# Performance work log

Measured on AMD Instinct MI355X. Metric: run time of the kernel, lower is better.

## Reference

```python
import math
import jax
import jax.numpy as jnp
from jax import lax
import numpy as np

D_MODEL = 4096
BATCH = 4
SEQ = 4096
DEPTH = 2

CTX_LEN = 256
GRID_W = 64
MIX_WIDTH = D_MODEL
BRANCH_W = MIX_WIDTH // 4
CHUNK = 64
EPS = 1e-6
F32 = jnp.float32

A_HEAD_DIM = 128
A_HEADS = BRANCH_W // A_HEAD_DIM
A_MIN_FORGET = 1e-6
B_HEADS = 4
B_KEY_W = BRANCH_W // 2
B_DK = B_KEY_W // B_HEADS
B_DV = BRANCH_W // B_HEADS
B_GATE_RANK = 16
B_GATE_NORM = 16.0
C_GROUP = 16
C_GROUPS = BRANCH_W // C_GROUP
C_STATE = 64
C_MAX_RE = -1e-4
DT_MIN = 1e-3
DT_MAX = 1e-1
D_HEADS = 4
D_KEY_W = BRANCH_W // 2
D_DK = D_KEY_W // D_HEADS
D_DV = BRANCH_W // D_HEADS
ROPE_BASE = 10000.0

IN_SPLITS = (
    BRANCH_W, BRANCH_W, BRANCH_W, BRANCH_W, BRANCH_W,
    B_KEY_W, B_KEY_W, BRANCH_W, B_GATE_RANK, B_GATE_RANK, BRANCH_W,
    BRANCH_W, BRANCH_W,
    D_KEY_W, D_KEY_W, BRANCH_W, BRANCH_W,
)
IN_WIDTH = sum(IN_SPLITS)


def rms_norm(x, g):
    xf = x.astype(F32)
    y = xf * lax.rsqrt(jnp.mean(xf * xf, axis=-1, keepdims=True) + EPS)
    return (y * g.astype(F32)).astype(x.dtype)


def head_layer_norm(x, g):
    xf = x.astype(F32)
    mu = jnp.mean(xf, axis=-1, keepdims=True)
    var = jnp.mean(jnp.square(xf - mu), axis=-1, keepdims=True)
    return ((xf - mu) * lax.rsqrt(var + EPS) * g.astype(F32)).astype(x.dtype)


def seg_flip(z, n_ctx):
    return jnp.concatenate([jnp.flip(z[:, :n_ctx], axis=1), jnp.flip(z[:, n_ctx:], axis=1)], axis=1)


def to_chunks(a):
    bsz, l = a.shape[:2]
    return jnp.moveaxis(a.reshape(bsz, l // CHUNK, CHUNK, *a.shape[2:]), 1, 0)


def from_chunks(a):
    a = jnp.moveaxis(a, 0, 1)
    return a.reshape(a.shape[0], -1, *a.shape[3:])


def split_columns(proj):
    offsets = np.cumsum(IN_SPLITS)[:-1].tolist()
    return jnp.split(proj, offsets, axis=-1)


def axial_rope(rows, n_ctx):
    quarter = D_DK // 4
    freqs = ROPE_BASE ** (-jnp.arange(quarter, dtype=F32) / quarter)
    t = jnp.arange(rows * GRID_W)
    r = (t // GRID_W).astype(F32)
    col = (t % GRID_W).astype(F32)
    ang = jnp.concatenate([r[:, None] * freqs, col[:, None] * freqs], axis=-1)
    ang = jnp.concatenate([jnp.zeros((n_ctx, D_DK // 2), F32), ang], axis=0)
    return jnp.cos(ang), jnp.sin(ang)


def apply_rope(x, cos, sin):
    half = x.shape[-1] // 2
    x1 = x[..., :half].astype(F32)
    x2 = x[..., half:].astype(F32)
    cs = cos[None, :, None, :]
    sn = sin[None, :, None, :]
    return jnp.concatenate([x1 * cs - x2 * sn, x1 * sn + x2 * cs], axis=-1).astype(x.dtype)


def gla_chunked(q, k, v, log_decay):
    bsz, _, h, dk = q.shape
    dv = v.shape[-1]
    lower = jnp.tril(jnp.ones((CHUNK, CHUNK), dtype=bool))[None, :, :, None, None]

    def step(state, inp):
        qi, ki, vi, gi = inp
        qi = qi.astype(F32)
        ki = ki.astype(F32)
        vi = vi.astype(F32)
        b = jnp.cumsum(gi, axis=1)
        diff = jnp.where(lower, b[:, :, None] - b[:, None, :], 0.0)
        rel = jnp.where(lower, jnp.exp(diff), 0.0)
        scores = jnp.einsum('bihd,bjhd,bijhd->bhij', qi, ki, rel)
        b_last = b[:, -1]
        o = (jnp.einsum('bhij,bjhe->bihe', scores, vi)
             + jnp.einsum('bihd,bhde->bihe', qi * jnp.exp(b), state))
        state = (state * jnp.exp(b_last)[..., None]
                 + jnp.einsum('bjhd,bjhe->bhde', ki * jnp.exp(b_last[:, None] - b), vi))
        return state, o

    s0 = jnp.zeros((bsz, h, dk, dv), F32)
    _, o = lax.scan(step, s0, (to_chunks(q), to_chunks(k), to_chunks(v), to_chunks(log_decay.astype(F32))))
    return from_chunks(o).astype(v.dtype)


def retention_chunked(q, k, v, log_gamma):
    bsz, _, h, dk = q.shape
    dv = v.shape[-1]
    pos = jnp.arange(CHUNK, dtype=F32)
    lg = log_gamma.astype(F32)
    rel = pos[:, None] - pos[None, :]
    dmat = jnp.where(rel[None] >= 0, jnp.exp(lg[:, None, None] * jnp.maximum(rel, 0.0)[None]), 0.0)
    xi = jnp.exp(lg[None, :] * (pos[:, None] + 1.0))[None, :, :, None]
    zeta = jnp.exp(lg[None, :] * (CHUNK - 1.0 - pos[:, None]))[None, :, :, None]
    chunk_decay = jnp.exp(lg * CHUNK)[None, :, None, None]

    def step(state, inp):
        qi, ki, vi = inp
        qi = qi.astype(F32)
        ki = ki.astype(F32)
        vi = vi.astype(F32)
        scores = jnp.einsum('bihd,bjhd->bhij', qi, ki) * dmat[None]
        o = (jnp.einsum('bhij,bjhe->bihe', scores, vi)
             + jnp.einsum('bihd,bhde->bihe', qi, state) * xi)
        state = state * chunk_decay + jnp.einsum('bjhd,bjhe->bhde', ki * zeta, vi)
        return state, o

    s0 = jnp.zeros((bsz, h, dk, dv), F32)
    _, o = lax.scan(step, s0, (to_chunks(q), to_chunks(k), to_chunks(v)))
    return from_chunks(o).astype(v.dtype)


def s5_scan(u, lam_re, lam_im, log_dt, b_re, b_im, c_re, c_im):
    lam = lax.complex(jnp.minimum(lam_re.astype(F32), C_MAX_RE), lam_im.astype(F32))
    dt = jnp.exp(log_dt.astype(F32))[:, None]
    lam_bar = jnp.exp(lam * dt)
    b_bar = ((lam_bar - 1.0) / lam)[..., None] * lax.complex(b_re.astype(F32), b_im.astype(F32))
    bu = jnp.einsum('gph,blgh->blgp', b_bar, u.astype(F32).astype(jnp.complex64))
    a = jnp.broadcast_to(lam_bar, bu.shape)

    def combine(e1, e2):
        a1, b1 = e1
        a2, b2 = e2
        return a1 * a2, a2 * b1 + b2

    _, states = lax.associative_scan(combine, (a, bu), axis=1)
    c_mat = lax.complex(c_re.astype(F32), c_im.astype(F32))
    return jnp.einsum('ghp,blgp->blgh', c_mat, states).real


def hgrn2_branch(q, f_fwd, f_bwd, i, gate, lower_bound, norm_g, n_ctx):
    bsz, l, _ = q.shape

    def heads(a):
        return a.reshape(bsz, l, A_HEADS, A_HEAD_DIM)

    qh, ih = heads(q), heads(i)

    def direction(qd, zd, idd, lb):
        lb = lb.reshape(A_HEADS, A_HEAD_DIM).astype(F32)
        z = heads(zd).astype(F32)
        f = lb + (1.0 - lb) * jax.nn.sigmoid(z)
        log_f = jnp.log(jnp.maximum(f, A_MIN_FORGET))
        key = (1.0 - lb) * jax.nn.sigmoid(-z)
        return gla_chunked(qd, key.astype(qd.dtype), idd, log_f)

    o_f = direction(qh, f_fwd, ih, lower_bound[0])
    o_b = seg_flip(direction(seg_flip(qh, n_ctx), seg_flip(f_bwd, n_ctx), seg_flip(ih, n_ctx), lower_bound[1]), n_ctx)
    o = rms_norm(o_f + o_b, norm_g).reshape(bsz, l, BRANCH_W)
    return o * jax.nn.silu(gate)


def gla_branch(q, k, v, lr_fwd, lr_bwd, gate, w_gk, b_gk, norm_g, n_ctx):
    bsz, l, _ = q.shape
    qh = q.reshape(bsz, l, B_HEADS, B_DK) * (B_DK ** -0.5)
    kh = k.reshape(bsz, l, B_HEADS, B_DK)
    vh = v.reshape(bsz, l, B_HEADS, B_DV)

    def log_decay(lr, w, b):
        g = jax.nn.log_sigmoid((lr @ w + b).astype(F32)) / B_GATE_NORM
        return g.reshape(bsz, l, B_HEADS, B_DK)

    o_f = gla_chunked(qh, kh, vh, log_decay(lr_fwd, w_gk[0], b_gk[0]))
    o_b = seg_flip(gla_chunked(seg_flip(qh, n_ctx), seg_flip(kh, n_ctx), seg_flip(vh, n_ctx),
                               log_decay(seg_flip(lr_bwd, n_ctx), w_gk[1], b_gk[1])), n_ctx)
    o = rms_norm(o_f + o_b, norm_g).reshape(bsz, l, BRANCH_W)
    return o * jax.nn.silu(gate)


def s5_branch(u, gate, lam_re, lam_im, log_dt, b_re, b_im, c_re, c_im, d, w_glu, b_glu, n_ctx):
    bsz, l, _ = u.shape
    ug = u.reshape(bsz, l, C_GROUPS, C_GROUP)
    y_f = s5_scan(ug, lam_re[0], lam_im[0], log_dt[0], b_re[0], b_im[0], c_re[0], c_im[0])
    y_b = seg_flip(s5_scan(seg_flip(ug, n_ctx), lam_re[1], lam_im[1], log_dt[1],
                           b_re[1], b_im[1], c_re[1], c_im[1]), n_ctx)
    y = (y_f + y_b + d.astype(F32) * ug.astype(F32)).reshape(bsz, l, BRANCH_W).astype(u.dtype)
    z = jax.nn.gelu(y)
    out = z * jax.nn.sigmoid(z @ w_glu + b_glu)
    return out * jax.nn.silu(gate)


def retention_branch(q, k, v, gate, log_gamma, norm_g, cos, sin, n_ctx):
    bsz, l, _ = q.shape
    qh = apply_rope(q.reshape(bsz, l, D_HEADS, D_DK), cos, sin) * (D_DK ** -0.5)
    kh = apply_rope(k.reshape(bsz, l, D_HEADS, D_DK), cos, sin)
    vh = v.reshape(bsz, l, D_HEADS, D_DV)
    o_f = retention_chunked(qh, kh, vh, log_gamma[0])
    o_b = seg_flip(retention_chunked(seg_flip(qh, n_ctx), seg_flip(kh, n_ctx), seg_flip(vh, n_ctx), log_gamma[1]), n_ctx)
    o = head_layer_norm(o_f + o_b, norm_g).reshape(bsz, l, BRANCH_W)
    return o * jax.nn.silu(gate)


def setup_inputs(seed: int = 0) -> dict:
    key = jax.random.key(seed)
    ks = jax.random.split(key, 27)

    def nrm(k, shape, scale):
        return jax.random.normal(k, shape, F32) * scale

    n_idx = jnp.arange(C_STATE, dtype=F32)
    gammas = 1.0 - 2.0 ** (-5.0 - jnp.arange(D_HEADS, dtype=F32))
    gamma_logit = jnp.log(gammas) - jnp.log1p(-gammas)
    return {
        'x': nrm(ks[0], (BATCH, SEQ, D_MODEL), 1.0),
        'c': nrm(ks[1], (BATCH, D_MODEL), 1.0),
        'ctx': nrm(ks[2], (BATCH, CTX_LEN, D_MODEL), 1.0),
        'c_ctx': nrm(ks[3], (D_MODEL,), 1.0),
        'norm_g': 1.0 + nrm(ks[4], (DEPTH, D_MODEL), 0.02),
        'w_ada': nrm(ks[5], (DEPTH, D_MODEL, 3 * D_MODEL), 0.5 * D_MODEL ** -0.5),
        'b_ada': nrm(ks[6], (DEPTH, 3 * D_MODEL), 0.02),
        'w_in': nrm(ks[7], (DEPTH, D_MODEL, IN_WIDTH), D_MODEL ** -0.5),
        'hgrn_lb_logits': nrm(ks[8], (DEPTH, 2, BRANCH_W), 0.1),
        'hgrn_norm_g': 1.0 + nrm(ks[9], (DEPTH, A_HEAD_DIM), 0.02),
        'gla_w_gk': nrm(ks[10], (DEPTH, 2, B_GATE_RANK, B_KEY_W), B_GATE_RANK ** -0.5),
        'gla_b_gk': nrm(ks[11], (DEPTH, 2, B_KEY_W), 0.1),
        'gla_norm_g': 1.0 + nrm(ks[12], (DEPTH, B_DV), 0.02),
        's5_lam_re': -0.5 + nrm(ks[13], (DEPTH, 2, C_GROUPS, C_STATE), 0.01),
        's5_lam_im': math.pi * n_idx + nrm(ks[14], (DEPTH, 2, C_GROUPS, C_STATE), 0.01),
        's5_log_dt': jax.random.uniform(ks[15], (DEPTH, 2, C_GROUPS), F32, math.log(DT_MIN), math.log(DT_MAX)),
        's5_b_re': nrm(ks[16], (DEPTH, 2, C_GROUPS, C_STATE, C_GROUP), (2 * C_GROUP) ** -0.5),
# ... rest of the reference not shown
```

## Files before the change

kernel.hip:

```cpp
#include <hip/hip_runtime.h>
#include <cstdio>
#include <cstdint>
#define ONE_LAUNCH 1
namespace pg8 {
#define PG8_LAS __attribute__((address_space(3)))
typedef unsigned short bf16_t;
typedef short bf16x8 __attribute__((ext_vector_type(8)));
typedef float f32x4 __attribute__((ext_vector_type(4)));
typedef unsigned u32x4 __attribute__((ext_vector_type(4)));
constexpr int BM = 256, BK = 64, HALF = 128, HTB = HALF * BK * 2  , STAGE_BYTES = 8 * HTB, NXCD = 8, WGM = 8;

__host__ __device__ __forceinline__ int lds_byte(int r, int c) { const int st = (r >> 4) * 2 + (c >> 5), rr = r & 15, cc = c & 31, ob = rr * 64 + cc * 2; return st * 1024 + (ob ^ (((ob >> 9) & 1) << 5)); }
__host__ __device__ __forceinline__ void stage_rc(int b, int& R, int& C) { const int st = b / 1024, sb = b % 1024, swz = sb ^ (((sb >> 9) & 1) << 5); R = (st >> 1) * 16 + swz / 64; C = (st & 1) * 32 + (swz % 64) / 2; }
__host__ __device__ __forceinline__ int perm32(int rho) { const int n = rho >> 4, i = rho & 15; return 8 * (i >> 2) + 4 * n + (i & 3); }

struct Unit { int pm, pn; };
struct Gemm { const bf16_t* A; const bf16_t* Bt; int ld, N, K; };

struct StaticOrder {
    int nM, nN, nwg, G, c;
    __host__ __device__ void init(int M, int N, int G_, int c_) { nM = M / BM; nN = N / BM; nwg = nM * nN; G = G_; c = c_; }
    __host__ __device__ bool next(int i, Unit& u) const {
        const long L = (long)i * G + c; if (L >= nwg) return false;
        int wgid = (int)L; { const int q = nwg / NXCD, r = nwg % NXCD, xcd = wgid % NXCD, off = wgid / NXCD; wgid = (xcd < r ? xcd * (q + 1) : r * (q + 1) + (xcd - r) * q) + off; }
// ... 200 lines not shown
            XB_SPIN(xb_ld(&bar[XB_XGEN(b.x)]) == gen, bar);
            __builtin_amdgcn_fence(__ATOMIC_ACQUIRE, "agent");
            asm volatile("s_waitcnt vmcnt(0)" ::: "memory");
        }
    }
    __syncthreads();
}

#define GAS __attribute__((address_space(1)))
typedef unsigned short bf16;
typedef unsigned v4u __attribute__((ext_vector_type(4)));
typedef unsigned v2u __attribute__((ext_vector_type(2)));
typedef float f32x4 __attribute__((ext_vector_type(4)));
#define LDS_WAIT() asm volatile("s_waitcnt lgkmcnt(0)" ::: "memory")

constexpr int DM = 4096, NBATCH = 4, SEQ = 4096, NCTX = 256, LTOT = NCTX + SEQ, MROWS = NBATCH * LTOT;
constexpr int NIN = 13344, NP = 13568, NPG = 13312;
constexpr int CA_Q = 0, CA_FF = 1024, CA_FB = 2048, CA_I = 3072, CA_G = 4096;
constexpr int CB_Q = 5120, CB_K = 5632, CB_V = 6144, CB_G = 7168;
constexpr int CC_U = 8192, CC_G = 9216;
constexpr int CD_Q = 10240, CD_K = 10752, CD_V = 11264, CD_G = 12288;
constexpr int CB_LF = 13312, CB_LB = 13328;
constexpr float EPSN = 1e-6f;

constexpr size_t WS_CTL = 0, CTL_BYTES = 1u << 20;
constexpr size_t WS_WIN = WS_CTL + CTL_BYTES;
constexpr size_t WS_WOUT = WS_WIN + (size_t)NP * DM * 2;
constexpr size_t WS_WGLU = WS_WOUT + (size_t)2 * DM * DM * 2;
constexpr size_t WS_WLR = WS_WGLU + (size_t)2 * 1024 * 1024 * 2;
constexpr size_t WS_MOD = WS_WLR + (size_t)32 * DM * 2;
constexpr size_t WS_HN = WS_MOD + (size_t)2 * 5 * 12288 * 4;
constexpr size_t WS_P = WS_HN + (size_t)MROWS * DM * 2;
constexpr size_t WS_HC = WS_P + (size_t)MROWS * NP * 2;
constexpr size_t WS_HL = WS_HC + (size_t)NBATCH * NCTX * DM * 4;
constexpr size_t WS_O = WS_HL + (size_t)NBATCH * SEQ * DM * 4;
constexpr size_t WS_Z = WS_O + (size_t)MROWS * DM * 2;
constexpr size_t WS_RAW = WS_Z + (size_t)MROWS * 1024 * 2;
constexpr size_t WS_CPART = WS_RAW + (size_t)2 * MROWS * DM * 2;
constexpr size_t WS_END = WS_CPART + (size_t)4 * NBATCH * NCTX * DM * 4;

constexpr int RING_BYTES = 131072, LDSCTL_OFF = 146944, MISC_OFF = LDSCTL_OFF + 320, LDS_BYTES = 147456;
constexpr int CW_BAR = 1024;

struct Args { const float* in[27]; float* out; unsigned char* ws; int ph_lo, ph_hi; };
typedef const __attribute__((address_space(4))) Args* KP;
#define KARGS() ({ KP _p = (KP)__builtin_amdgcn_kernarg_segment_ptr(); asm volatile("" : "+s"(_p)); _p; })
// ... 34 lines not shown
__device__ __forceinline__ float log_sigmoidf_(float x) { return fminf(x, 0.f) - log1pf(__expf(-fabsf(x))); }
__device__ __forceinline__ float gelu_tanhf_(float y) { const float t = 0.7978845608028654f * (y + 0.044715f * y * y * y); const float e = __expf(2.f * t); return 0.5f * y * (1.f + (1.f - 2.f / (e + 1.f))); }
__device__ __forceinline__ void sincos_acc(float x, float& s, float& c) {
    const float k = rintf(x * 0.63661977236758134f);
    float r = fmaf(-k, 1.57079637050628662109375f, x);
    r = fmaf(-k, -4.37113882867379e-8f, r);
    const int q = ((int)k) & 3;
    const float r2 = r * r;
    const float sp = r + r * r2 * (-1.6666654611e-1f + r2 * (8.3321608736e-3f + r2 * (-1.9515295891e-4f)));
    const float cp = 1.0f - 0.5f * r2 + r2 * r2 * (4.166664568298827e-2f + r2 * (-1.388731625493765e-3f + r2 * 2.443315711809948e-5f));
    s = (q == 0) ? sp : (q == 1) ? cp : (q == 2) ? -sp : -cp;
    c = (q == 0) ? cp : (q == 1) ? -sp : (q == 2) ? -cp : sp;
}
__device__ __forceinline__ int flip_pos(int p) { return p < NCTX ? (NCTX - 1 - p) : (LTOT + NCTX - 1 - p); }

struct EpiStoreBf16 {
    static constexpr bool PERM = true, AFTER_DRAIN = false;
    bf16* O; int ldc;
    __device__ __forceinline__ void operator()(const pg8::f32x4 (&acc)[2][2][4][2], const pg8::Unit& u, int wr, int wc, int fr, int fq) const {
        const int row0 = u.pm * 256 + wr * 64 + fr, col0 = u.pn * 256 + wc * 32 + 8 * fq;
#pragma unroll
        for (int ai = 0; ai < 2; ++ai)
#pragma unroll
            for (int m = 0; m < 4; ++m) { bf16* rowp = O + (size_t)(row0 + ai * 128 + m * 16) * ldc + col0;
#pragma unroll
                for (int bj = 0; bj < 2; ++bj) { const pg8::f32x4 v0 = acc[ai][bj][m][0], v1 = acc[ai][bj][m][1];
                    pg8::u32x4 w; w.x = pg8::cvt_pk_bf16(v0[0], v0[1]); w.y = pg8::cvt_pk_bf16(v0[2], v0[3]); w.z = pg8::cvt_pk_bf16(v1[0], v1[1]); w.w = pg8::cvt_pk_bf16(v1[2], v1[3]);
                    __builtin_nontemporal_store(w, (pg8::u32x4*)(rowp + bj * 128)); } }
    }
};
struct EpiGlu {
    static constexpr bool PERM = true, AFTER_DRAIN = false;
    const bf16* Z; const bf16* P; bf16* O; const float* bias;
    __device__ __forceinline__ void operator()(const pg8::f32x4 (&acc)[2][2][4][2], const pg8::Unit& u, int wr, int wc, int fr, int fq) const {
        const int row0 = u.pm * 256 + wr * 64 + fr, col0 = u.pn * 256 + wc * 32 + 8 * fq;
#pragma unroll
        for (int ai = 0; ai < 2; ++ai)
#pragma unroll
            for (int m = 0; m < 4; ++m) { const size_t row = (size_t)(row0 + ai * 128 + m * 16);
#pragma unroll
                for (int bj = 0; bj < 2; ++bj) { const int col = col0 + bj * 128;
                    const pg8::u32x4 z8 = *(const pg8::u32x4*)(Z + row * 1024 + col), g8 = *(const pg8::u32x4*)(P + row * NP + CC_G + col);
                    const pg8::f32x4 b0 = *(const pg8::f32x4*)(bias + col), b1 = *(const pg8::f32x4*)(bias + col + 4);
                    const pg8::f32x4 v0 = acc[ai][bj][m][0] + b0, v1 = acc[ai][bj][m][1] + b1;
                    float o[8];
                    o[0] = lo_bf(z8.x) * sigmoidf_(v0[0]) * siluf_(lo_bf(g8.x)); o[1] = hi_bf(z8.x) * sigmoidf_(v0[1]) * siluf_(hi_bf(g8.x));
                    o[2] = lo_bf(z8.y) * sigmoidf_(v0[2]) * siluf_(lo_bf(g8.y)); o[3] = hi_bf(z8.y) * sigmoidf_(v0[3]) * siluf_(hi_bf(g8.y));
                    o[4] = lo_bf(z8.z) * sigmoidf_(v1[0]) * siluf_(lo_bf(g8.z)); o[5] = hi_bf(z8.z) * sigmoidf_(v1[1]) * siluf_(hi_bf(g8.z));
                    o[6] = lo_bf(z8.w) * sigmoidf_(v1[2]) * siluf_(lo_bf(g8.w)); o[7] = hi_bf(z8.w) * sigmoidf_(v1[3]) * siluf_(hi_bf(g8.w));
                    pg8::u32x4 w; w.x = pg8::cvt_pk_bf16(o[0], o[1]); w.y = pg8::cvt_pk_bf16(o[2], o[3]); w.z = pg8::cvt_pk_bf16(o[4], o[5]); w.w = pg8::cvt_pk_bf16(o[6], o[7]);
                    *(pg8::u32x4*)(O + row * DM + 2048 + col) = w; } }
    }
};
struct EpiOut {
    static constexpr bool PERM = false, AFTER_DRAIN = false;
    const float* src_ctx; const float* src_lat; float* dst_ctx; float* dst_lat; const float* modl;
    __device__ __forceinline__ void operator()(const pg8::f32x4 (&acc)[2][2][4][2], const pg8::Unit& u, int wr, int wc, int fr, int fq) const {
        const int b = u.pm / 17, t = u.pm % 17;
        const float* gt = modl + (size_t)(t == 0 ? 4 : b) * 12288 + 8192;
        const size_t rbase = (t == 0) ? (size_t)b * NCTX : (size_t)b * SEQ + (size_t)(t - 1) * 256;
        const float* src = (t == 0) ? src_ctx : src_lat; float* dst = (t == 0) ? dst_ctx : dst_lat;
        const int rr0 = wr * 64 + fr, col0 = u.pn * 256 + wc * 32 + 4 * fq;
        pg8::f32x4 gv[2][2];
#pragma unroll
        for (int bj = 0; bj < 2; ++bj)
// ... 97 lines not shown
            const int k0 = wave * 512;
#pragma unroll 8
            for (int k = 0; k < 512; ++k) { const float w = W[(size_t)(k0 + k) * 12288];
                acc0 += sc[0 * DM + k0 + k] * w; acc1 += sc[1 * DM + k0 + k] * w; acc2 += sc[2 * DM + k0 + k] * w; acc3 += sc[3 * DM + k0 + k] * w; acc4 += sc[4 * DM + k0 + k] * w; }
            red[(wave * 5 + 0) * 64 + lane] = acc0; red[(wave * 5 + 1) * 64 + lane] = acc1; red[(wave * 5 + 2) * 64 + lane] = acc2; red[(wave * 5 + 3) * 64 + lane] = acc3; red[(wave * 5 + 4) * 64 + lane] = acc4;
            __syncthreads();
            if (tid < 320) { const int bi = tid / 64, cl = tid % 64; float s = 0.f;
#pragma unroll
                for (int w = 0; w < 8; ++w) s += red[(w * 5 + bi) * 64 + cl];
                mod[(size_t)(layer * 5 + bi) * 12288 + u * 64 + cl] = s + bada[u * 64 + cl]; }
            __syncthreads();
        }
        __syncthreads();
    }
    {
        LAS float* scr = (LAS float*)(lds + wave * 16384);
        const int gw = bid * 8 + wave, NGW = G * 8;
        const float* win = kp->in[7] + (size_t)layer * DM * NIN; const float* wout = kp->in[25] + (size_t)layer * DM * DM; const float* wglu = kp->in[21] + (size_t)layer * 1024 * 1024;
        bf16* WIN = (bf16*)(ws + WS_WIN); bf16* WOUT = (bf16*)(ws + WS_WOUT) + (size_t)layer * DM * DM; bf16* WGLU = (bf16*)(ws + WS_WGLU) + (size_t)layer * 1024 * 1024;
        constexpr int I_IN = 64 * (NIN / 32), I_OUT = 64 * (DM / 32), I_GLU = 16 * 32;
        for (int it = gw; it < I_IN + I_OUT + I_GLU; it += NGW) {
            int r = it;
            if (r < I_IN) { const int kb = r / (NIN / 32), nb = r % (NIN / 32), nd = nb * 32;
                if (nd < NPG) { const int ns = nd < 7168 ? nd : nd + 32; transpose_item(win, DM, NIN, ns, kb * 64, WIN, nd, scr, lane); }
                else transpose_item(win, DM, NIN, 7168, kb * 64, (bf16*)(ws + WS_WLR), 0, scr, lane);
                continue; }
            r -= I_IN;
            if (r < I_OUT) { const int kb = r / (DM / 32), nb = r % (DM / 32); transpose_item(wout, DM, DM, nb * 32, kb * 64, WOUT, nb * 32, scr, lane); continue; }
            r -= I_OUT;
            { const int kb = r / 32, nb = r % 32; transpose_item(wglu, 1024, 1024, nb * 32, kb * 64, WGLU, nb * 32, scr, lane); }
        }
    }
}

__device__ __forceinline__ void phase_b(KP kp, int layer, LAS unsigned char* lds, int lane, int wave, int bid, int G) {
    typedef short bf16x8_ __attribute__((ext_vector_type(8)));
    unsigned char* ws = kp->ws;
    const float* src_ctx = kp->in[2];
    const float* src_lat = kp->in[0];
    const float* mod = (const float*)(ws + WS_MOD) + (size_t)layer * 5 * 12288;
    const float* ng = kp->in[4] + (size_t)layer * DM;
    bf16* HN = (bf16*)(ws + WS_HN); bf16* P = (bf16*)(ws + WS_P); const bf16* WLR = (const bf16*)(ws + WS_WLR);
    LAS unsigned char* T = lds;
    LAS f32x4* red = (LAS f32x4*)(lds + 131072);
    const int q = lane >> 4, ii = lane & 15;
    for (int grp = bid; grp < MROWS / 16; grp += G) {
#pragma unroll
// ... 21 lines not shown
            }
            s = wave_sum(s);
            const float rstd = 1.0f / sqrtf(s * (1.0f / DM) + EPSN);
#pragma unroll
            for (int j = 0; j < 16; ++j) { const int col = 4 * (lane + 64 * j);
                const f32x4 g4 = *(const f32x4*)(ng + col), sh = *(const f32x4*)(md + col), sc = *(const f32x4*)(md + DM + col);
                const f32x4 y = v[j] * rstd * g4 * (sc + 1.0f) + sh;
                v2u o; o.x = cvtpk(y.x, y.y); o.y = cvtpk(y.z, y.w);
                *(v2u*)(HN + (size_t)row * DM + col) = o;
                *(LAS v2u*)(T + rl * 8192 + ((((col >> 3) ^ rl) & 511) << 4) + ((col & 7) << 1)) = o; }
        }
        __syncthreads();
        f32x4 acc0 = (f32x4){0.f, 0.f, 0.f, 0.f}, acc1 = (f32x4){0.f, 0.f, 0.f, 0.f};
#pragma unroll 8
        for (int ks = 0; ks < 16; ++ks) { const int k0 = 512 * wave + 32 * ks + 8 * q;
            const bf16x8_ a = *(const LAS bf16x8_*)(T + ii * 8192 + ((((k0 >> 3) ^ ii) & 511) << 4));
            const bf16x8_ b0 = *(const bf16x8_*)(WLR + (size_t)ii * DM + k0), b1 = *(const bf16x8_*)(WLR + (size_t)(16 + ii) * DM + k0);
            acc0 = __builtin_amdgcn_mfma_f32_16x16x32_bf16(a, b0, acc0, 0, 0, 0); acc1 = __builtin_amdgcn_mfma_f32_16x16x32_bf16(a, b1, acc1, 0, 0, 0); }
        if (wave > 0) { red[((wave - 1) * 2 + 0) * 64 + lane] = acc0; red[((wave - 1) * 2 + 1) * 64 + lane] = acc1; }
        __syncthreads();
        if (wave == 0) {
#pragma unroll
            for (int w2 = 0; w2 < 7; ++w2) { acc0 = acc0 + red[(w2 * 2 + 0) * 64 + lane]; acc1 = acc1 + red[(w2 * 2 + 1) * 64 + lane]; }
            bf16* pr = P + (size_t)(grp * 16 + 4 * q) * NP + CB_LF + ii;
            pr[0] = (bf16)f2bf(acc0.x); pr[NP] = (bf16)f2bf(acc0.y); pr[2 * NP] = (bf16)f2bf(acc0.z); pr[3 * NP] = (bf16)f2bf(acc0.w);
            pr[16] = (bf16)f2bf(acc1.x); pr[NP + 16] = (bf16)f2bf(acc1.y); pr[2 * NP + 16] = (bf16)f2bf(acc1.z); pr[3 * NP + 16] = (bf16)f2bf(acc1.w);
        }
    }
    __syncthreads();
}

template <int MODE>
__device__ __forceinline__ void naive_lin_unit(KP kp, int layer, int b, int hd, int dir, LAS unsigned char* lds, int tid) {
    constexpr int DV = MODE == 0 ? 128 : 256, NPART = 512 / DV, ND = 128 / NPART;
    LAS float* qs = (LAS float*)lds; LAS float* ks = qs + 256; LAS float* dsv = ks + 256; LAS float* po = dsv + 256;
    const int e = tid % DV, part = tid / DV, d0 = part * ND;
    const bf16* P = (const bf16*)(kp->ws + WS_P); bf16* RAW = (bf16*)(kp->ws + WS_RAW) + (size_t)dir * MROWS * DM;
    float s[ND];
#pragma unroll
    for (int i = 0; i < ND; ++i) s[i] = 0.f;
    const int qcol = (MODE == 0 ? CA_Q : MODE == 1 ? CB_Q : CD_Q) + hd * 128;
    const int kcol = (MODE == 0 ? (dir ? CA_FB : CA_FF) : MODE == 1 ? CB_K : CD_K) + hd * 128;
    const int vcol = (MODE == 0 ? CA_I : MODE == 1 ? CB_V : CD_V) + hd * DV;
    const int ocol = (MODE == 0 ? 0 : MODE == 1 ? 1024 : 3072) + hd * DV;
    const int d = tid & 127;
    float lbv = 0.f, bias = 0.f, gam = 0.f, frq = 0.f, wg[16];
#pragma unroll
    for (int r = 0; r < 16; ++r) wg[r] = 0.f;
    if (tid < 128) {
// ... 55 lines not shown
    { float cr_, ci_; s5_coef(kp, ld, g, lane, lbr, lbi, cr_, ci_); }
    bf16x8_ bA[8];
    {
        const float* bre = kp->in[16] + (size_t)(ld * 64 + g) * 64 * 16; const float* bim = kp->in[17] + (size_t)(ld * 64 + g) * 64 * 16;
#pragma unroll
        for (int mt = 0; mt < 8; ++mt) { const int p = 8 * mt + (ii >> 1); float l0, l1, cr, ci; s5_coef(kp, ld, g, p, l0, l1, cr, ci);
#pragma unroll
            for (int j = 0; j < 8; ++j) { const int h = 8 * (q & 1) + j; const float br = bre[p * 16 + h], bi = bim[p * 16 + h];
                const float v = (ii & 1) ? (cr * bi + ci * br) : (cr * br - ci * bi);
                const unsigned hv = f2bf(v); const unsigned lv = f2bf(v - __builtin_bit_cast(float, hv << 16));
                bA[mt][j] = (short)(q < 2 ? hv : lv); } }
    }
    bf16x8_ cA[4];
    {
        const float* cre = kp->in[18] + (size_t)(ld * 64 + g) * 16 * 64 + ii * 64; const float* cim = kp->in[19] + (size_t)(ld * 64 + g) * 16 * 64 + ii * 64;
#pragma unroll
        for (int ks = 0; ks < 4; ++ks)
#pragma unroll
            for (int j = 0; j < 8; ++j) { const int p = 16 * ks + 4 * q + (j >> 1); const float v = (j & 1) ? -cim[p] : cre[p]; cA[ks][j] = (short)f2bf(v); }
    }
    const bf16* P = (const bf16*)(kp->ws + WS_P); bf16* RAW = (bf16*)(kp->ws + WS_RAW) + (size_t)dir * MROWS * DM;
    float xr = 0.f, xi = 0.f;
    v4u ua, un;
#define S5_LOADA(dst, ti_) do { const int ps_ = 16 * (ti_) + ii; const int l_ = dir ? flip_pos(ps_) : ps_; dst = *(const v4u*)(P + ((size_t)b * LTOT + l_) * NP + CC_U + g * 16 + 8 * (q & 1)); } while (0)
    v4u un2;
    S5_LOADA(ua, 0); S5_LOADA(un, 1); un2 = un;
    for (int ti = 0; ti < LTOT / 16; ++ti) {
        if (ti + 2 < LTOT / 16) S5_LOADA(un2, ti + 2);
        const bf16x8_ uf = __builtin_bit_cast(bf16x8_, ua);
#pragma unroll
        for (int mt = 0; mt < 8; ++mt) { const f32x4 c4 = __builtin_amdgcn_mfma_f32_16x16x32_bf16(bA[mt], uf, ((f32x4){0.f, 0.f, 0.f, 0.f}), 0, 0, 0);
            *(LAS f32x4*)(BU + ii * S5_BUS + 16 * mt + 4 * q) = c4; }
        asm volatile("s_waitcnt lgkmcnt(0)" ::: "memory");
        f32x2s bu[16];
#pragma unroll
        for (int t = 0; t < 16; ++t) bu[t] = *(const LAS f32x2s*)(BU + t * S5_BUS + 2 * lane);
#pragma unroll
        for (int t = 0; t < 16; ++t) { const float nxr = lbr * xr - lbi * xi + bu[t].x, nxi = lbr * xi + lbi * xr + bu[t].y; xr = nxr; xi = nxi;
            *(LAS unsigned*)(X + t * S5_XS + 2 * lane) = cvtpk(xr, xi); }
        asm volatile("s_waitcnt lgkmcnt(0)" ::: "memory");
        f32x4 y = (f32x4){0.f, 0.f, 0.f, 0.f};
#pragma unroll
        for (int ks = 0; ks < 4; ++ks) { const bf16x8_ xb_ = *(const LAS bf16x8_*)(X + ii * S5_XS + 32 * ks + 8 * q); y = __builtin_amdgcn_mfma_f32_16x16x32_bf16(cA[ks], xb_, y, 0, 0, 0); }
        {
            const int ps_ = 16 * ti + ii; const int l_ = dir ? flip_pos(ps_) : ps_;
            v2u ov; ov.x = cvtpk(y.x, y.y); ov.y = cvtpk(y.z, y.w);
            *(v2u*)(RAW + ((size_t)b * LTOT + l_) * DM + 2048 + g * 16 + 4 * q) = ov;
// ... 141 lines not shown
#pragma unroll
            for (int e = 0; e < 8; ++e) { st[e] = MFMA16(ka0, trfrag(Vr, LA_SQ, 0, 16 * e, lane), st[e]); st[e] = MFMA16(ka1, trfrag(Vr, LA_SQ, 32, 16 * e, lane), st[e]); st[e] = st[e] * el; }
        }
        __syncthreads();
    }
#undef LA_PREFETCH
}
constexpr int L2_IMG = 64 * LA_SQ * 2;
constexpr int L2_BUF = 3 * L2_IMG;
constexpr int L2_SB = 2 * L2_BUF, L2_VEC = L2_SB + 64 * LA_SJ * 2, L2_AUX = L2_VEC + 2 * 256 * 4, L2_END = L2_AUX + 4 * 64 * 20 * 4;
static_assert(L2_END <= LDSCTL_OFF && 2 * 64 * 33 * 4 <= 4 * 64 * 20 * 4, "LA2 LDS map");
constexpr float LOG2E_F = 1.4426950408889634f;
__device__ __forceinline__ float ex2(float x) { return __builtin_amdgcn_exp2f(x); }
__device__ __forceinline__ float lg2(float x) { return __builtin_amdgcn_logf(x); }
__device__ __forceinline__ float rdlane(float x, int l) { return __builtin_bit_cast(float, __builtin_amdgcn_readlane(__builtin_bit_cast(int, x), l)); }
#define L2_BAR() do { asm volatile("s_waitcnt lgkmcnt(0)" ::: "memory"); __builtin_amdgcn_s_barrier(); asm volatile("" ::: "memory"); } while (0)

template <int MODE>
__device__ __forceinline__ void la_unit2(KP kp, int layer, int b, int hd, int dir, int half, LAS unsigned char* lds, int tid, int lane, int w) {
    LAS bf16* Sb = (LAS bf16*)(lds + L2_SB);
    LAS float* vec = (LAS float*)(lds + L2_VEC);
    LAS float* aux = (LAS float*)(lds + L2_AUX);
    const bf16* P = (const bf16*)(kp->ws + WS_P); bf16* RAW = (bf16*)(kp->ws + WS_RAW) + (size_t)dir * MROWS * DM;
    const int qcol = (MODE == 0 ? CA_Q : MODE == 1 ? CB_Q : CD_Q) + hd * 128;
    const int kcol = (MODE == 0 ? (dir ? CA_FB : CA_FF) : MODE == 1 ? CB_K : CD_K) + hd * 128;
    const int vcol0 = (MODE == 0 ? CA_I + hd * 128 : (MODE == 1 ? CB_V : CD_V) + hd * 256 + half * 128);
    const int ocol = (MODE == 0 ? hd * 128 : (MODE == 1 ? 1024 : 3072) + hd * 256 + half * 128);
    const int NCH = LTOT / 64;
    float lg = 0.f;
    if (MODE == 0) { const float* lbl = kp->in[8];
        if (tid < 128) { float v = 0.f; if (layer == 1) v = 1.0f / (1.0f + expf(-(lbl[(2 + dir) * 1024 + hd * 128 + tid] - lbl[dir * 1024 + hd * 128 + tid]))); aux[tid] = v; aux[128 + tid] = 1.0f - v; } }
    if (MODE == 2) { lg = log_sigmoidf_(kp->in[23][(layer * 2 + dir) * 4 + hd]) * LOG2E_F;
        for (int i = tid; i < 64 * 32; i += 512) { const int pos = i >> 5, jj = i & 31; float sn, cs; sincos_acc((float)pos * exp2f(-(float)jj * (13.287712379549449f / 32.0f)), sn, cs); aux[pos * 33 + jj] = cs; aux[64 * 33 + pos * 33 + jj] = sn; }
        if (tid < 256) { vec[tid] = exp2f(32.f * lg); vec[256 + tid] = exp2f(32.f * lg); } }
    __syncthreads();
    if (w < 4) {
        const int pw = w;
        const int cbase = 32 * pw;
        const int isk = pw >> 1, jb = 32 * (pw & 1);
        bf16x8 wA[2]; f32x4 bias4[2];
        wA[0] = wA[1] = (bf16x8){0, 0, 0, 0, 0, 0, 0, 0}; bias4[0] = bias4[1] = (f32x4){0.f, 0.f, 0.f, 0.f};
        if (MODE == 1) {
#pragma unroll
            for (int grp = 0; grp < 2; ++grp) { const int c0 = cbase + 16 * grp;
                const float* wg = kp->in[10] + (size_t)(layer * 2 + dir) * 16 * 512 + hd * 128 + c0 + (lane & 15); const float* bg = kp->in[11] + (layer * 2 + dir) * 512 + hd * 128 + c0 + 4 * (lane >> 4);
                const int q_ = lane >> 4;
#pragma unroll
                for (int j = 0; j < 8; ++j) { const float wf = wg[(8 * (q_ & 1) + j) * 512]; const unsigned hi = f2bf(wf); const unsigned lo = f2bf(wf - __builtin_bit_cast(float, hi << 16)); wA[grp][j] = (short)(q_ < 2 ? hi : lo); }
                bias4[grp] = (f32x4){bg[0], bg[1], bg[2], bg[3]}; }
        }
        v4u pa[4], pb[4], pv[4], pg[4], na[4], nb_[4], nv[4], ng[4];
        pg[0] = pg[1] = pg[2] = pg[3] = (v4u){0u, 0u, 0u, 0u}; ng[0] = ng[1] = ng[2] = ng[3] = (v4u){0u, 0u, 0u, 0u};
#define L2_PREFETCH(n, pa, pb, pv, pg) do { const int p_ = 64 * (n) + lane; const int l_ = dir ? flip_pos(p_) : p_; const bf16* pr_ = P + ((size_t)b * LTOT + l_) * NP; \
            const int ac_ = (MODE == 2) ? ((isk ? kcol : qcol) + jb) : (qcol + cbase); const int bc_ = (MODE == 2) ? ac_ + 64 : (kcol + cbase); \
            _Pragma("unroll") for (int k_ = 0; k_ < 4; ++k_) { pa[k_] = *(const v4u*)(pr_ + ac_ + 8 * k_); pb[k_] = *(const v4u*)(pr_ + bc_ + 8 * k_); pv[k_] = *(const v4u*)(pr_ + vcol0 + 32 * pw + 8 * k_); } \
            if (MODE == 1) { _Pragma("unroll") for (int nt_ = 0; nt_ < 4; ++nt_) { const int p2_ = 64 * (n) + 16 * nt_ + (lane & 15); const int l2_ = dir ? flip_pos(p2_) : p2_; \
                pg[nt_] = *(const v4u*)(P + ((size_t)b * LTOT + l2_) * NP + CB_LF + dir * 16 + 8 * ((lane >> 4) & 1)); } } } while (0)
#define L2_GROUP(n, bi, grp) do { \
            LAS bf16* QT_ = (LAS bf16*)(lds + (bi) * L2_BUF); LAS bf16* KT_ = QT_ + 64 * LA_SQ; LAS float* ev_ = vec + (bi) * 256; \
            float xa[16], xb[16]; unpack8(pa[2 * (grp)], xa); unpack8(pa[2 * (grp) + 1], xa + 8); unpack8(pb[2 * (grp)], xb); unpack8(pb[2 * (grp) + 1], xb + 8); \
            if (MODE == 2) { \
                const int p_ = 64 * (n) + lane; const int l_ = dir ? flip_pos(p_) : p_; const bool lat = l_ >= NCTX; const int t_ = l_ - NCTX; const int pos = (jb < 32) ? (t_ >> 6) : (t_ & 63); \
                const float dq = isk ? ex2((float)(31 - lane) * lg) : ex2((float)(lane - 31) * lg) * 0.08838834764831845f; \
                const int j0_ = jb + 16 * (grp); float o1[16], o2[16]; \
                _Pragma("unroll") for (int c = 0; c < 16; ++c) { float cs = 1.f, sn = 0.f; if (lat) { cs = aux[pos * 33 + ((j0_ + c) & 31)]; sn = aux[64 * 33 + pos * 33 + ((j0_ + c) & 31)]; } \
                    o1[c] = (xa[c] * cs - xb[c] * sn) * dq; o2[c] = (xa[c] * sn + xb[c] * cs) * dq; } \
                LAS bf16* T_ = isk ? KT_ : QT_; \
                *(LAS v4u*)(T_ + lane * LA_SQ + j0_) = pack8c(o1); *(LAS v4u*)(T_ + lane * LA_SQ + j0_ + 8) = pack8c(o1 + 8); \
                *(LAS v4u*)(T_ + lane * LA_SQ + 64 + j0_) = pack8c(o2); *(LAS v4u*)(T_ + lane * LA_SQ + 64 + j0_ + 8) = pack8c(o2 + 8); \
            } else { \
                const int c0_ = cbase + 16 * (grp); float g[16]; \
                if (MODE == 0) { \
                    _Pragma("unroll") for (int c = 0; c < 16; ++c) { const float r = __builtin_amdgcn_rcpf(1.0f + ex2(-LOG2E_F * xb[c]));        \
                        const float lb_ = aux[c0_ + c], om_ = aux[128 + c0_ + c]; \
                        g[c] = lg2(fmaxf(fmaf(om_, r, lb_), 1e-6f)); xb[c] = fmaf(-om_, r, om_); }                                          \
                } else { \
                    LAS float* XL = aux + pw * (64 * 20);                 \
                    _Pragma("unroll") for (int nt = 0; nt < 4; ++nt) { f32x4 x = MFMA16(wA[grp], __builtin_bit_cast(bf16x8, pg[nt]), ((f32x4){0.f, 0.f, 0.f, 0.f})); x = x + bias4[grp]; \
                        f32x4 gg; gg.x = (fminf(x.x, 0.f) * LOG2E_F - lg2(1.0f + ex2(-LOG2E_F * fabsf(x.x)))) * (1.0f / 16.0f); gg.y = (fminf(x.y, 0.f) * LOG2E_F - lg2(1.0f + ex2(-LOG2E_F * fabsf(x.y)))) * (1.0f / 16.0f); \
                        gg.z = (fminf(x.z, 0.f) * LOG2E_F - lg2(1.0f + ex2(-LOG2E_F * fabsf(x.z)))) * (1.0f / 16.0f); gg.w = (fminf(x.w, 0.f) * LOG2E_F - lg2(1.0f + ex2(-LOG2E_F * fabsf(x.w)))) * (1.0f / 16.0f); \
// ... 134 lines not shown
        else if (u < 192) { LA_TIDS(); const int v = u - 128; la_unit2<2>(KARGS(), layer, v >> 4, (v >> 2) & 3, (v >> 1) & 1, v & 1, lds, t2, ln2, wv2); }
        else { LA_TIDS(); const int wu = (u - 192) * 8 + wv2; s5_unit(KARGS(), layer, wu >> 7, (wu >> 1) & 63, wu & 1, lds + wv2 * S5_WAVE_BYTES, ln2); }
    }
}

__device__ __forceinline__ float row16_sum(float x) {
    x += dpp_f<0xB1, 0xf>(x); x += dpp_f<0x4E, 0xf>(x); x += dpp_f<0x141, 0xf>(x); x += dpp_f<0x140, 0xf>(x); return x;
}
__device__ __forceinline__ float row32_sum(float x) { x = row16_sum(x); return x + __shfl_xor(x, 16); }
__device__ __forceinline__ void phase_e(KP kp, int layer, int lane, int wave, int bid, int G) {
    unsigned char* ws = kp->ws;
    const bf16* P = (const bf16*)(ws + WS_P); const bf16* RF = (const bf16*)(ws + WS_RAW); const bf16* RB = RF + (size_t)MROWS * DM;
    bf16* O = (bf16*)(ws + WS_O); bf16* Z = (bf16*)(ws + WS_Z);
    float ga[8], gb[8], gd[8], sd0[8], sd1[8];
    {
        const float* pa_ = kp->in[9] + layer * 128 + 8 * (lane & 15); const float* pb_ = kp->in[12] + layer * 256 + 8 * (lane & 31); const float* pd_ = kp->in[24] + layer * 256 + 8 * (lane & 31);
        const float* ps_ = kp->in[20] + layer * 1024 + 8 * lane;
#pragma unroll
        for (int e = 0; e < 8; ++e) { ga[e] = pa_[e]; gb[e] = pb_[e]; gd[e] = pd_[e]; sd0[e] = ps_[e]; sd1[e] = ps_[512 + e]; }
    }
    const int gw = bid * 8 + wave, NGW = G * 8;
    for (int row = gw; row < MROWS; row += NGW) {
        if (layer == 1 && (row % LTOT) < NCTX) continue;
        const bf16* pr = P + (size_t)row * NP + 8 * lane; const bf16* rf = RF + (size_t)row * DM + 8 * lane; const bf16* rb = RB + (size_t)row * DM + 8 * lane;
        bf16* orow = O + (size_t)row * DM + 8 * lane; bf16* zrow = Z + (size_t)row * 1024 + 8 * lane;
        v4u f_[8], b_[8], g_[8];
#pragma unroll
        for (int pt = 0; pt < 4; ++pt)
#pragma unroll
            for (int h = 0; h < 2; ++h) { f_[2 * pt + h] = *(const v4u*)(rf + 1024 * pt + 512 * h); b_[2 * pt + h] = *(const v4u*)(rb + 1024 * pt + 512 * h); }
#pragma unroll
        for (int h = 0; h < 2; ++h) { g_[h] = *(const v4u*)(pr + CA_G + 512 * h); g_[2 + h] = *(const v4u*)(pr + CB_G + 512 * h); g_[4 + h] = *(const v4u*)(pr + CC_U + 512 * h); g_[6 + h] = *(const v4u*)(pr + CD_G + 512 * h); }
#pragma unroll
        for (int h = 0; h < 2; ++h) {
            float x[8], y[8], gt[8];
            unpack8(f_[h], x); unpack8(b_[h], y); unpack8(g_[h], gt);
            float s = 0.f;
#pragma unroll
            for (int e = 0; e < 8; ++e) { x[e] += y[e]; s += x[e] * x[e]; }
            float r = 1.0f / sqrtf(row16_sum(s) * (1.0f / 128.0f) + EPSN);
#pragma unroll
            for (int e = 0; e < 8; ++e) x[e] = x[e] * r * ga[e] * siluf_(gt[e]);
            *(v4u*)(orow + 512 * h) = pack8c(x);
            unpack8(f_[2 + h], x); unpack8(b_[2 + h], y); unpack8(g_[2 + h], gt);
            s = 0.f;
#pragma unroll
            for (int e = 0; e < 8; ++e) { x[e] += y[e]; s += x[e] * x[e]; }
            r = 1.0f / sqrtf(row32_sum(s) * (1.0f / 256.0f) + EPSN);
#pragma unroll
            for (int e = 0; e < 8; ++e) x[e] = x[e] * r * gb[e] * siluf_(gt[e]);
            *(v4u*)(orow + 1024 + 512 * h) = pack8c(x);
            unpack8(f_[6 + h], x); unpack8(b_[6 + h], y); unpack8(g_[6 + h], gt);
            s = 0.f;
#pragma unroll
            for (int e = 0; e < 8; ++e) { x[e] += y[e]; s += x[e]; }
// ... 117 lines not shown
```

Baseline: 5.865 ms.

## Store projection output in per-head column blocks of 512 for contiguous branch reads

The input-projection output P is now written as 26 column blocks of 512 elements, each with stride 512 per row instead of the full 13568-wide row. The weight columns are permuted during the weight transpose so that each head's q/k/v (or forget/input) slices sit together in one block. The low-rank gate outputs go to a separate compact region. Consumers in the scan branches, the S5 loader, the GLU epilogue and phase_e are updated to match. The aim is to make the per-head streaming loads in the recurrent branches contiguous and cache-friendly, at the cost of more complex index math and scattered GEMM epilogue stores.

Result: no change. 5.848 ms (-0.3%).

```diff
diff --git a/kernel.hip b/kernel.hip
--- a/kernel.hip
+++ b/kernel.hip
@@ -246,6 +246,9 @@
 constexpr int CD_Q = 10240, CD_K = 10752, CD_V = 11264, CD_G = 12288;
 constexpr int CB_LF = 13312, CB_LB = 13328;
 constexpr float EPSN = 1e-6f;
+constexpr size_t P_BLK_ELEMS = (size_t)NBATCH * (NCTX + SEQ) * 512;
+constexpr size_t P_LRB_OFF = (size_t)26 * P_BLK_ELEMS;
+__device__ __forceinline__ size_t p_off(size_t row, int col) { return (size_t)(col >> 9) * P_BLK_ELEMS + row * 512 + (col & 511); }
 
 constexpr size_t WS_CTL = 0, CTL_BYTES = 1u << 20;
 constexpr size_t WS_WIN = WS_CTL + CTL_BYTES;
@@ -326,7 +329,7 @@
 #pragma unroll
         for (int ai = 0; ai < 2; ++ai)
 #pragma unroll
-            for (int m = 0; m < 4; ++m) { bf16* rowp = O + (size_t)(row0 + ai * 128 + m * 16) * ldc + col0;
+            for (int m = 0; m < 4; ++m) { bf16* rowp = O + p_off((size_t)(row0 + ai * 128 + m * 16), col0);
 #pragma unroll
                 for (int bj = 0; bj < 2; ++bj) { const pg8::f32x4 v0 = acc[ai][bj][m][0], v1 = acc[ai][bj][m][1];
                     pg8::u32x4 w; w.x = pg8::cvt_pk_bf16(v0[0], v0[1]); w.y = pg8::cvt_pk_bf16(v0[2], v0[3]); w.z = pg8::cvt_pk_bf16(v1[0], v1[1]); w.w = pg8::cvt_pk_bf16(v1[2], v1[3]);
@@ -344,7 +347,7 @@
             for (int m = 0; m < 4; ++m) { const size_t row = (size_t)(row0 + ai * 128 + m * 16);
 #pragma unroll
                 for (int bj = 0; bj < 2; ++bj) { const int col = col0 + bj * 128;
-                    const pg8::u32x4 z8 = *(const pg8::u32x4*)(Z + row * 1024 + col), g8 = *(const pg8::u32x4*)(P + row * NP + CC_G + col);
+                    const pg8::u32x4 z8 = *(const pg8::u32x4*)(Z + row * 1024 + col), g8 = *(const pg8::u32x4*)(P + p_off(row, CC_G + col));
                     const pg8::f32x4 b0 = *(const pg8::f32x4*)(bias + col), b1 = *(const pg8::f32x4*)(bias + col + 4);
                     const pg8::f32x4 v0 = acc[ai][bj][m][0] + b0, v1 = acc[ai][bj][m][1] + b1;
                     float o[8];
@@ -488,7 +491,14 @@
         for (int it = gw; it < I_IN + I_OUT + I_GLU; it += NGW) {
             int r = it;
             if (r < I_IN) { const int kb = r / (NIN / 32), nb = r % (NIN / 32), nd = nb * 32;
-                if (nd < NPG) { const int ns = nd < 7168 ? nd : nd + 32; transpose_item(win, DM, NIN, ns, kb * 64, WIN, nd, scr, lane); }
+                if (nd < NPG) { int ns;
+                    if (nd < 4096) { const int h = nd >> 9, r = nd & 511; ns = (r >> 7) * 1024 + h * 128 + (r & 127); }
+                    else if (nd < 5120) ns = nd;
+                    else if (nd < 7168) { const int h = (nd - 5120) >> 9, r = (nd - 5120) & 511; ns = r < 128 ? 5120 + h * 128 + r : r < 256 ? 5632 + h * 128 + (r - 128) : 6144 + h * 256 + (r - 256); }
+                    else if (nd < 10240) ns = nd + 32;
+                    else if (nd < 12288) { const int h = (nd - 10240) >> 9, r = (nd - 10240) & 511; ns = r < 128 ? 10272 + h * 128 + r : r < 256 ? 10784 + h * 128 + (r - 128) : 11296 + h * 256 + (r - 256); }
+                    else ns = nd + 32;
+                    transpose_item(win, DM, NIN, ns, kb * 64, WIN, nd, scr, lane); }
                 else transpose_item(win, DM, NIN, 7168, kb * 64, (bf16*)(ws + WS_WLR), 0, scr, lane);
                 continue; }
             r -= I_IN;
@@ -556,9 +566,9 @@
         if (wave == 0) {
 #pragma unroll
             for (int w2 = 0; w2 < 7; ++w2) { acc0 = acc0 + red[(w2 * 2 + 0) * 64 + lane]; acc1 = acc1 + red[(w2 * 2 + 1) * 64 + lane]; }
-            bf16* pr = P + (size_t)(grp * 16 + 4 * q) * NP + CB_LF + ii;
-            pr[0] = (bf16)f2bf(acc0.x); pr[NP] = (bf16)f2bf(acc0.y); pr[2 * NP] = (bf16)f2bf(acc0.z); pr[3 * NP] = (bf16)f2bf(acc0.w);
-            pr[16] = (bf16)f2bf(acc1.x); pr[NP + 16] = (bf16)f2bf(acc1.y); pr[2 * NP + 16] = (bf16)f2bf(acc1.z); pr[3 * NP + 16] = (bf16)f2bf(acc1.w);
+            bf16* pr = P + P_LRB_OFF + (size_t)(grp * 16 + 4 * q) * 32 + ii;
+            pr[0] = (bf16)f2bf(acc0.x); pr[32] = (bf16)f2bf(acc0.y); pr[64] = (bf16)f2bf(acc0.z); pr[96] = (bf16)f2bf(acc0.w);
+            pr[16] = (bf16)f2bf(acc1.x); pr[48] = (bf16)f2bf(acc1.y); pr[80] = (bf16)f2bf(acc1.z); pr[112] = (bf16)f2bf(acc1.w);
         }
     }
     __syncthreads();
@@ -660,7 +670,7 @@
     const bf16* P = (const bf16*)(kp->ws + WS_P); bf16* RAW = (bf16*)(kp->ws + WS_RAW) + (size_t)dir * MROWS * DM;
     float xr = 0.f, xi = 0.f;
     v4u ua, un;
-#define S5_LOADA(dst, ti_) do { const int ps_ = 16 * (ti_) + ii; const int l_ = dir ? flip_pos(ps_) : ps_; dst = *(const v4u*)(P + ((size_t)b * LTOT + l_) * NP + CC_U + g * 16 + 8 * (q & 1)); } while (0)
+#define S5_LOADA(dst, ti_) do { const int ps_ = 16 * (ti_) + ii; const int l_ = dir ? flip_pos(ps_) : ps_; dst = *(const v4u*)(P + p_off((size_t)b * LTOT + l_, CC_U + g * 16 + 8 * (q & 1))); } while (0)
     v4u un2;
     S5_LOADA(ua, 0); S5_LOADA(un, 1); un2 = un;
     for (int ti = 0; ti < LTOT / 16; ++ti) {
@@ -848,9 +858,10 @@
     LAS float* vec = (LAS float*)(lds + L2_VEC);
     LAS float* aux = (LAS float*)(lds + L2_AUX);
     const bf16* P = (const bf16*)(kp->ws + WS_P); bf16* RAW = (bf16*)(kp->ws + WS_RAW) + (size_t)dir * MROWS * DM;
-    const int qcol = (MODE == 0 ? CA_Q : MODE == 1 ? CB_Q : CD_Q) + hd * 128;
-    const int kcol = (MODE == 0 ? (dir ? CA_FB : CA_FF) : MODE == 1 ? CB_K : CD_K) + hd * 128;
-    const int vcol0 = (MODE == 0 ? CA_I + hd * 128 : (MODE == 1 ? CB_V : CD_V) + hd * 256 + half * 128);
+    const bf16* Pb = P + (size_t)((MODE == 0 ? 0 : MODE == 1 ? 10 : 20) + hd) * P_BLK_ELEMS;
+    const int qcol = 0;
+    const int kcol = (MODE == 0 ? (dir ? 256 : 128) : 128);
+    const int vcol0 = (MODE == 0 ? 384 : 256 + half * 128);
     const int ocol = (MODE == 0 ? hd * 128 : (MODE == 1 ? 1024 : 3072) + hd * 256 + half * 128);
     const int NCH = LTOT / 64;
     float lg = 0.f;
@@ -877,11 +888,11 @@
         }
         v4u pa[4], pb[4], pv[4], pg[4], na[4], nb_[4], nv[4], ng[4];
         pg[0] = pg[1] = pg[2] = pg[3] = (v4u){0u, 0u, 0u, 0u}; ng[0] = ng[1] = ng[2] = ng[3] = (v4u){0u, 0u, 0u, 0u};
-#define L2_PREFETCH(n, pa, pb, pv, pg) do { const int p_ = 64 * (n) + lane; const int l_ = dir ? flip_pos(p_) : p_; const bf16* pr_ = P + ((size_t)b * LTOT + l_) * NP; \
+#define L2_PREFETCH(n, pa, pb, pv, pg) do { const int p_ = 64 * (n) + lane; const int l_ = dir ? flip_pos(p_) : p_; const bf16* pr_ = Pb + ((size_t)b * LTOT + l_) * 512; \
             const int ac_ = (MODE == 2) ? ((isk ? kcol : qcol) + jb) : (qcol + cbase); const int bc_ = (MODE == 2) ? ac_ + 64 : (kcol + cbase); \
             _Pragma("unroll") for (int k_ = 0; k_ < 4; ++k_) { pa[k_] = *(const v4u*)(pr_ + ac_ + 8 * k_); pb[k_] = *(const v4u*)(pr_ + bc_ + 8 * k_); pv[k_] = *(const v4u*)(pr_ + vcol0 + 32 * pw + 8 * k_); } \
             if (MODE == 1) { _Pragma("unroll") for (int nt_ = 0; nt_ < 4; ++nt_) { const int p2_ = 64 * (n) + 16 * nt_ + (lane & 15); const int l2_ = dir ? flip_pos(p2_) : p2_; \
-                pg[nt_] = *(const v4u*)(P + ((size_t)b * LTOT + l2_) * NP + CB_LF + dir * 16 + 8 * ((lane >> 4) & 1)); } } } while (0)
+                pg[nt_] = *(const v4u*)(P + P_LRB_OFF + ((size_t)b * LTOT + l2_) * 32 + dir * 16 + 8 * ((lane >> 4) & 1)); } } } while (0)
 #define L2_GROUP(n, bi, grp) do { \
             LAS bf16* QT_ = (LAS bf16*)(lds + (bi) * L2_BUF); LAS bf16* KT_ = QT_ + 64 * LA_SQ; LAS float* ev_ = vec + (bi) * 256; \
             float xa[16], xb[16]; unpack8(pa[2 * (grp)], xa); unpack8(pa[2 * (grp) + 1], xa + 8); unpack8(pb[2 * (grp)], xb); unpack8(pb[2 * (grp) + 1], xb + 8); \
@@ -1062,7 +1073,7 @@
     const int gw = bid * 8 + wave, NGW = G * 8;
     for (int row = gw; row < MROWS; row += NGW) {
         if (layer == 1 && (row % LTOT) < NCTX) continue;
-        const bf16* pr = P + (size_t)row * NP + 8 * lane; const bf16* rf = RF + (size_t)row * DM + 8 * lane; const bf16* rb = RB + (size_t)row * DM + 8 * lane;
+        const bf16* pr = P + (size_t)row * 512 + 8 * lane; const bf16* rf = RF + (size_t)row * DM + 8 * lane; const bf16* rb = RB + (size_t)row * DM + 8 * lane;
         bf16* orow = O + (size_t)row * DM + 8 * lane; bf16* zrow = Z + (size_t)row * 1024 + 8 * lane;
         v4u f_[8], b_[8], g_[8];
 #pragma unroll
@@ -1070,7 +1081,7 @@
 #pragma unroll
             for (int h = 0; h < 2; ++h) { f_[2 * pt + h] = *(const v4u*)(rf + 1024 * pt + 512 * h); b_[2 * pt + h] = *(const v4u*)(rb + 1024 * pt + 512 * h); }
 #pragma unroll
-        for (int h = 0; h < 2; ++h) { g_[h] = *(const v4u*)(pr + CA_G + 512 * h); g_[2 + h] = *(const v4u*)(pr + CB_G + 512 * h); g_[4 + h] = *(const v4u*)(pr + CC_U + 512 * h); g_[6 + h] = *(const v4u*)(pr + CD_G + 512 * h); }
+        for (int h = 0; h < 2; ++h) { g_[h] = *(const v4u*)(pr + ((CA_G >> 9) + h) * P_BLK_ELEMS); g_[2 + h] = *(const v4u*)(pr + ((CB_G >> 9) + h) * P_BLK_ELEMS); g_[4 + h] = *(const v4u*)(pr + ((CC_U >> 9) + h) * P_BLK_ELEMS); g_[6 + h] = *(const v4u*)(pr + ((CD_G >> 9) + h) * P_BLK_ELEMS); }
 #pragma unroll
         for (int h = 0; h < 2; ++h) {
             float x[8], y[8], gt[8];
```
